# Kernel tuning notes

Hardware: AMD Instinct MI355X
Metric: run time of the kernel (lower is better)

Reference implementation:

```python
import math
import jax, jax.numpy as jnp
from jax import lax
import numpy as np

D_MODEL = 2048
BATCH = 16
SEQ = 256
DEPTH = 4
DEC_BATCH = 4
DEC_SEQ = 1024
PAST_LEN = 512

GRID_W = 64
N_MIXERS = 4
N_LAYERS_A = (DEPTH + N_MIXERS - 1) // N_MIXERS
N_LAYERS_B = (DEPTH + N_MIXERS - 2) // N_MIXERS
N_LAYERS_C = (DEPTH + N_MIXERS - 3) // N_MIXERS
N_LAYERS_D = (DEPTH + N_MIXERS - 4) // N_MIXERS
D_FF = 4 * D_MODEL
N_MOD = 6
RMS_EPS = 1e-6
ROPE_THETA = 10000.0
Q_BLOCK = 128

A_HEADS = 16
A_HALF_DIM = D_MODEL // A_HEADS // 2
A_V_DIM = 2 * A_HALF_DIM

B_HEADS = 8
B_DK = D_MODEL // 2 // B_HEADS
B_DV = D_MODEL // B_HEADS
B_CHUNK = 64
B_IN = 2 * B_HEADS * B_DK + 2 * B_HEADS * B_DV + 4 * B_HEADS

C_HEADS = 16
C_HEAD_DIM = D_MODEL // C_HEADS
NA_ROWS_MAX = 8
NA_COLS = 16
NA_QCOLS = 16
NA_KCOLS = 32

D_HEADS = 32
D_KV_HEADS = 8
D_GROUP = D_HEADS // D_KV_HEADS
D_HEAD_DIM = D_MODEL // D_HEADS
WINDOW = 128


def rmsnorm(x, g):
    xf = x.astype(jnp.float32)
    y = xf * lax.rsqrt(jnp.mean(xf * xf, axis=-1, keepdims=True) + RMS_EPS)
    return (y * g.astype(jnp.float32)).astype(x.dtype)


def adaln_in(x, g, shift, scale):
    return rmsnorm(x, g) * (1.0 + scale) + shift


def modulation(cvec, w, b):
    m = (jax.nn.silu(cvec) @ w + b)[:, None, :]
    return jnp.split(m, N_MOD, axis=-1)


def sqrelu_mlp(h, w1, w2):
    return jnp.square(jax.nn.relu(h @ w1)) @ w2


def rope_half(x, pos):
    half = x.shape[-1] // 2
    inv = ROPE_THETA ** (-jnp.arange(half, dtype=jnp.float32) / half)
    ang = pos.astype(jnp.float32)[:, None] * inv
    ang = ang.reshape((pos.shape[0],) + (1,) * (x.ndim - 3) + (half,))
    cos, sin = jnp.cos(ang).astype(x.dtype), jnp.sin(ang).astype(x.dtype)
    x1, x2 = x[..., :half], x[..., half:]
    return jnp.concatenate([x1 * cos - x2 * sin, x1 * sin + x2 * cos], axis=-1)


def axial_rope(x):
    t = jnp.arange(x.shape[1])
    d = x.shape[-1] // 2
    return jnp.concatenate([rope_half(x[..., :d], t // GRID_W), rope_half(x[..., d:], t % GRID_W)], axis=-1)


def map_query_blocks(fn, q):
    B, T = q.shape[:2]
    nb = T // Q_BLOCK
    qb = jnp.swapaxes(q.reshape((B, nb, Q_BLOCK) + q.shape[2:]), 0, 1)
    out = lax.map(fn, (qb, jnp.arange(nb)))
    return jnp.swapaxes(out, 0, 1).reshape((B, T) + out.shape[3:])


def softmax_attn_block(qb, k, v):
    s = jnp.einsum('bqhd,bkhd->bhqk', qb, k, preferred_element_type=jnp.float32) * (qb.shape[-1] ** -0.5)
    p = jax.nn.softmax(s, axis=-1)
    return jnp.einsum('bhqk,bkhd->bqhd', p.astype(v.dtype), v)


def diff_split(h, w_in):
    B, T, _ = h.shape
    q, k, v = jnp.split(h @ w_in, 3, axis=-1)
    return (q.reshape(B, T, A_HEADS, 2, A_HALF_DIM), k.reshape(B, T, A_HEADS, 2, A_HALF_DIM),
            v.reshape(B, T, A_HEADS, A_V_DIM))


def diff_lambda(lam_p, lam_init):
    lp = lam_p.astype(jnp.float32)
    return jnp.exp(jnp.sum(lp[0] * lp[1], -1)) - jnp.exp(jnp.sum(lp[2] * lp[3], -1)) + lam_init


def diff_core(qb, k, v, lam):
    s = jnp.einsum('bqhjd,bkhjd->bhjqk', qb, k, preferred_element_type=jnp.float32) * (A_HALF_DIM ** -0.5)
    p = jax.nn.softmax(s, axis=-1)
    a = p[:, :, 0] - lam[None, :, None, None] * p[:, :, 1]
    return jnp.einsum('bhqk,bkhd->bqhd', a.astype(v.dtype), v)


def diff_out(o, subln, lam_init, w_out):
    B, T = o.shape[:2]
    return (rmsnorm(o, subln) * (1.0 - lam_init)).reshape(B, T, -1) @ w_out


def diff_attn_context(h, w_in, w_out, lam_p, subln, lam_init):
    B, T, _ = h.shape
    q, k, v = diff_split(h, w_in)
    lam = diff_lambda(lam_p, lam_init)
    o = map_query_blocks(lambda a: diff_core(a[0], k, v, lam), q)
    return diff_out(o, subln, lam_init, w_out), k.reshape(B, T, A_HEADS, A_V_DIM), v


def diff_attn_latent(h, ck, cv, w_in, w_out, lam_p, subln, lam_init):
    B, T, _ = h.shape
    q, k, v = diff_split(h, w_in)
    q, k = axial_rope(q), axial_rope(k)
    kk = jnp.concatenate([ck.reshape(B, ck.shape[1], A_HEADS, 2, A_HALF_DIM).astype(k.dtype), k], axis=1)
    vv = jnp.concatenate([cv.astype(v.dtype), v], axis=1)
    lam = diff_lambda(lam_p, lam_init)
    o = map_query_blocks(lambda a: diff_core(a[0], kk, vv, lam), q)
    return diff_out(o, subln, lam_init, w_out)


def mlstm_chunked(q, k, v, ig, lf, C0, n0, m0):
    B, T = q.shape[:2]
    L = B_CHUNK
    nc = T // L

    def to_chunks(a):
        return jnp.swapaxes(a.reshape((B, nc, L) + a.shape[2:]), 0, 1)

    xs = (to_chunks(q), to_chunks(k), to_chunks(v), to_chunks(ig), to_chunks(lf))
    causal = jnp.tril(jnp.ones((L, L), dtype=bool))

    def step(carry, xc):
        C, n, m = carry
        qc, kc, vc, ic, fc = xc
        b = jnp.cumsum(fc, axis=1)
        dm = b[:, :, None, :] - b[:, None, :, :] + ic[:, None, :, :]
        dm = jnp.where(causal[None, :, :, None], dm, -jnp.inf)
        inter = b + m[:, None, :]
        m_t = jnp.maximum(inter, jnp.max(dm, axis=2))
        w = jnp.exp(dm - m_t[:, :, None, :])
        a_in = jnp.exp(inter - m_t)
        sw = jnp.einsum('bthd,bshd->btsh', qc, kc, preferred_element_type=jnp.float32) * w
        num = (jnp.einsum('btsh,bshv->bthv', sw, vc, preferred_element_type=jnp.float32)
               + a_in[..., None] * jnp.einsum('bhvd,bthd->bthv', C, qc, preferred_element_type=jnp.float32))
        den = jnp.sum(sw, axis=2) + a_in * jnp.einsum('bhd,bthd->bth', n, qc, preferred_element_type=jnp.float32)
        h = num / jnp.maximum(jnp.abs(den), jnp.exp(-m_t))[..., None]
        wl, al = w[:, -1], a_in[:, -1]
        C_new = al[..., None, None] * C + jnp.einsum('bsh,bshv,bshd->bhvd', wl, vc, kc, preferred_element_type=jnp.float32)
        n_new = al[..., None] * n + jnp.einsum('bsh,bshd->bhd', wl, kc, preferred_element_type=jnp.float32)
        return (C_new, n_new, m_t[:, -1]), h

    init = (C0.astype(jnp.float32), n0.astype(jnp.float32), m0.astype(jnp.float32))
    (C, n, m), hs = lax.scan(step, init, xs)
    hs = jnp.swapaxes(hs, 0, 1).reshape(B, T, B_HEADS, B_DV)
    return hs, C, n, m


def mlstm_proj(h, w_in, gate_bias):
    B, T, _ = h.shape
    qk, vd = B_HEADS * B_DK, B_HEADS * B_DV
    q, k, v, o, g = jnp.split(h @ w_in, [qk, 2 * qk, 2 * qk + vd, 2 * qk + 2 * vd], axis=-1)
    q = q.reshape(B, T, B_HEADS, B_DK) * (B_DK ** -0.5)
    k = k.reshape(B, T, B_HEADS, B_DK)
    v = v.reshape(B, T, B_HEADS, B_DV)
    g = g.astype(jnp.float32).reshape(B, T, 4, B_HEADS) + gate_bias.astype(jnp.float32)
    return q, k, v, o, g


def _rev(a, d):
    return a if d == 0 else jnp.flip(a, axis=1)


def mlstm_bidir(q, k, v, g, C0, n0, m0):
    hsum, Cs, ns, ms = 0.0, [], [], []
    for d in range(2):
        ig = g[:, :, 2 * d]
        lf = jax.nn.log_sigmoid(g[:, :, 2 * d + 1])
        hd, Cd, nd, md = mlstm_chunked(_rev(q, d), _rev(k, d), _rev(v, d), _rev(ig, d), _rev(lf, d),
                                       C0[:, d], n0[:, d], m0[:, d])
        hsum = hsum + _rev(hd, d)
        Cs.append(Cd); ns.append(nd); ms.append(md)
    return hsum, jnp.stack(Cs, axis=1), jnp.stack(ns, axis=1), jnp.stack(ms, axis=1)


def mlstm_out(hsum, o, norm_w, w_out):
    B, T = hsum.shape[:2]
    hn = rmsnorm(hsum.astype(o.dtype), norm_w.reshape(B_HEADS, B_DV))
    return (hn.reshape(B, T, -1) * jax.nn.sigmoid(o)) @ w_out


def mlstm_context(h, w_in, gate_bias, norm_w, w_out):
    B = h.shape[0]
    q, k, v, o, g = mlstm_proj(h, w_in, gate_bias)
    C0 = jnp.zeros((B, 2, B_HEADS, B_DV, B_DK), jnp.float32)
    n0 = jnp.zeros((B, 2, B_HEADS, B_DK), jnp.float32)
    m0 = jnp.zeros((B, 2, B_HEADS), jnp.float32)
    hsum, C, n, m = mlstm_bidir(q, k, v, g, C0, n0, m0)
    return mlstm_out(hsum, o, norm_w, w_out), C, n, m


def mlstm_latent(h, C0, n0, m0, w_in, gate_bias, norm_w, w_out):
    q, k, v, o, g = mlstm_proj(h, w_in, gate_bias)
    hsum, _, _, _ = mlstm_bidir(q, k, v, g, C0, n0, m0)
    return mlstm_out(hsum, o, norm_w, w_out)


def na_split(h, w_in):
    B, T, _ = h.shape
    q, k, v = jnp.split(h @ w_in, 3, axis=-1)
    return tuple(a.reshape(B, T, C_HEADS, C_HEAD_DIM) for a in (q, k, v))


def na_context(h, w_in, w_out):
    B, T, _ = h.shape
    q, k, v = na_split(h, w_in)
    o = map_query_blocks(lambda a: softmax_attn_block(a[0], k, v), q)
    return o.reshape(B, T, -1) @ w_out, k, v


def na_latent(h, ck, cv, w_in, w_out, rpb):
    B, T, _ = h.shape
    rows = T // GRID_W
    kh = min(NA_ROWS_MAX, rows)
    q, k, v = na_split(h, w_in)
    ck, cv = ck.astype(k.dtype), cv.astype(v.dtype)
    qg = q.reshape(B, rows, GRID_W, C_HEADS, C_HEAD_DIM)
# ... rest of the reference not shown
```

## Files before the change

kernel.hip:

```cpp
#include <hip/hip_runtime.h>
#include <cstdio>
#include <cstdint>
#include <cmath>
namespace pg8 {
#define PG8_LAS __attribute__((address_space(3)))
typedef unsigned short bf16_t;
typedef short bf16x8 __attribute__((ext_vector_type(8)));
typedef float f32x4 __attribute__((ext_vector_type(4)));
typedef unsigned u32x4 __attribute__((ext_vector_type(4)));
constexpr int BM = 256, BK = 64, HALF = 128, HTB = HALF * BK * 2  , STAGE_BYTES = 8 * HTB, NXCD = 8, WGM = 8;

__host__ __device__ __forceinline__ int lds_byte(int r, int c) { const int st = (r >> 4) * 2 + (c >> 5), rr = r & 15, cc = c & 31, ob = rr * 64 + cc * 2; return st * 1024 + (ob ^ (((ob >> 9) & 1) << 5)); }
__host__ __device__ __forceinline__ void stage_rc(int b, int& R, int& C) { const int st = b / 1024, sb = b % 1024, swz = sb ^ (((sb >> 9) & 1) << 5); R = (st >> 1) * 16 + swz / 64; C = (st & 1) * 32 + (swz % 64) / 2; }
__host__ __device__ __forceinline__ int perm32(int rho) { const int n = rho >> 4, i = rho & 15; return 8 * (i >> 2) + 4 * n + (i & 3); }

struct Unit { int pm, pn; };
struct Gemm { const bf16_t* A; const bf16_t* Bt; int M, N, K; };

struct StaticOrder {
    int nM, nN, nwg, G, c;
    __host__ __device__ void init(int M, int N, int G_, int c_) { nM = M / BM; nN = N / BM; nwg = nM * nN; G = G_; c = c_; }
    __host__ __device__ bool next(int i, Unit& u) const {
        const long L = (long)i * G + c; if (L >= nwg) return false;
        int wgid = (int)L; { const int q = nwg / NXCD, r = nwg % NXCD, xcd = wgid % NXCD, off = wgid / NXCD; wgid = (xcd < r ? xcd * (q + 1) : r * (q + 1) + (xcd - r) * q) + off; }
        const int nig = WGM * nN, gid = wgid / nig, fm = gid * WGM, gsz = (nM - fm) < WGM ? (nM - fm) : WGM;
        u.pm = fm + ((wgid % nig) % gsz); u.pn = (wgid % nig) / gsz; return true;
    }
    __device__ __forceinline__ void a_ready(const Unit&) const {}
    __device__ __forceinline__ void done(const Unit&) const {}
};

__device__ __forceinline__ unsigned cvt_pk_bf16(float lo, float hi) { unsigned r; asm volatile("v_cvt_pk_bf16_f32 %0, %1, %2" : "=v"(r) : "v"(lo), "v"(hi)); return r; }
typedef float f32x2 __attribute__((ext_vector_type(2)));

struct EpiF32 {
    static constexpr bool PERM = false, AFTER_DRAIN = false;
    float* C; int ldc;
    __device__ __forceinline__ void operator()(const f32x4 (&acc)[2][2][4][2], const Unit& u, int wr, int wc, int fr, int fq) const {
        const int row0 = u.pm * BM + wr * 64 + fr, col0 = u.pn * BM + wc * 32 + 4 * fq;
#pragma unroll
        for (int ai = 0; ai < 2; ++ai)
#pragma unroll
            for (int m = 0; m < 4; ++m) { float* rowp = C + (size_t)(row0 + ai * HALF + m * 16) * ldc + col0;
#pragma unroll
                for (int bj = 0; bj < 2; ++bj)
#pragma unroll
                    for (int n = 0; n < 2; ++n) *(f32x4*)(rowp + bj * HALF + n * 16) = acc[ai][bj][m][n]; }
    }
};
template <bool ACT> struct EpiBf16 {
    static constexpr bool PERM = true, AFTER_DRAIN = false;
    bf16_t* O; int ldc;
    __device__ __forceinline__ void operator()(const f32x4 (&acc)[2][2][4][2], const Unit& u, int wr, int wc, int fr, int fq) const {
        const int row0 = u.pm * BM + wr * 64 + fr, col0 = u.pn * BM + wc * 32 + 8 * fq;
#pragma unroll
        for (int ai = 0; ai < 2; ++ai)
#pragma unroll
            for (int m = 0; m < 4; ++m) { bf16_t* rowp = O + (size_t)(row0 + ai * HALF + m * 16) * ldc + col0;
#pragma unroll
                for (int bj = 0; bj < 2; ++bj) { f32x4 v0 = acc[ai][bj][m][0], v1 = acc[ai][bj][m][1];
#pragma unroll
                    for (int e = 0; e < 4; ++e) { if (ACT) { const float a = fmaxf(v0[e], 0.f), b = fmaxf(v1[e], 0.f); v0[e] = a * a; v1[e] = b * b; } }
                    u32x4 w; w.x = cvt_pk_bf16(v0[0], v0[1]); w.y = cvt_pk_bf16(v0[2], v0[3]); w.z = cvt_pk_bf16(v1[0], v1[1]); w.w = cvt_pk_bf16(v1[2], v1[3]);
                    *(u32x4*)(rowp + bj * HALF) = w; } }
    }
};
struct EpiInProj {
    static constexpr bool PERM = true, AFTER_DRAIN = false;
    bf16_t* O; int ldc;
    float* ck; float* cv;
    int kc0, vc0, kw;
    int rope_cols;
    const float* rtab;
    __device__ __forceinline__ void operator()(const f32x4 (&acc)[2][2][4][2], const Unit& u, int wr, int wc, int fr, int fq) const {
        const int row0 = u.pm * BM + wr * 64 + fr, colt = u.pn * BM, col0 = colt + wc * 32 + 8 * fq;
        float* cdst = nullptr; int ccol = 0;
        if (u.pm < 16 && ck != nullptr) {
            if (colt >= kc0 && colt < kc0 + kw) { cdst = ck; ccol = col0 - kc0; }
            else if (colt >= vc0 && colt < vc0 + kw) { cdst = cv; ccol = col0 - vc0; }
        }
        const bool rope = (u.pm >= 16) && (colt < rope_cols);
#pragma unroll
        for (int ai = 0; ai < 2; ++ai)
#pragma unroll
            for (int m = 0; m < 4; ++m) {
                const int row = row0 + ai * HALF + m * 16;
                bf16_t* rowp = O + (size_t)row * ldc + col0;
                int pos = 0; if (rope) { const int t = row & 1023; pos = (wc & 1) ? (t & 63) : (t >> 6); }
                const f32x4* tb = (const f32x4*)(rtab + (pos * 16 + 8 * (fq & 1)) * 2);
#pragma unroll
                for (int bj = 0; bj < 2; ++bj) { f32x4 v0 = acc[ai][bj][m][0], v1 = acc[ai][bj][m][1];
                    if (rope) {
                        const f32x4 t0 = tb[0], t1 = tb[1], t2 = tb[2], t3 = tb[3];
                        const float cs[8] = {t0[0], t0[2], t1[0], t1[2], t2[0], t2[2], t3[0], t3[2]};
                        const float sn[8] = {t0[1], t0[3], t1[1], t1[3], t2[1], t2[3], t3[1], t3[3]};
#pragma unroll
                        for (int e = 0; e < 4; ++e) {
                            const float a = v0[e], pa = __shfl_xor(a, 32), b = v1[e], pb = __shfl_xor(b, 32);
                            v0[e] = (fq < 2) ? a * cs[e] - pa * sn[e] : pa * sn[e] + a * cs[e];
                            v1[e] = (fq < 2) ? b * cs[4 + e] - pb * sn[4 + e] : pb * sn[4 + e] + b * cs[4 + e];
                        }
                    }
                    u32x4 w; w.x = cvt_pk_bf16(v0[0], v0[1]); w.y = cvt_pk_bf16(v0[2], v0[3]); w.z = cvt_pk_bf16(v1[0], v1[1]); w.w = cvt_pk_bf16(v1[2], v1[3]);
                    *(u32x4*)(rowp + bj * HALF) = w;
                    if (cdst) { float* cp = cdst + (size_t)row * kw + ccol + bj * HALF; *(f32x4*)cp = v0; *(f32x4*)(cp + 4) = v1; }
                } }
    }
};

template <class Epi, class Sched, bool ALIGN_EPI = false, bool SP2 = false>
__device__ __forceinline__ void gemm_phase(PG8_LAS unsigned char* lds, const Gemm g, const Sched& S, const Epi& E) {
    int tid_raw = threadIdx.x; asm volatile("" : "+v"(tid_raw));
    const int tid = tid_raw, wid = __builtin_amdgcn_readfirstlane(tid >> 6), lane = tid & 63, wr = wid >> 2, wc = wid & 3, fr = lane & 15, fq = lane >> 4;
    const int K = g.K, nt = K / BK;
    unsigned voffA[2], voffB[2];
#pragma unroll
    for (int i = 0; i < 2; ++i) { int R, C; stage_rc(tid * 16 + i * 8192, R, C); const int Rb = Epi::PERM ? ((R & ~31) + perm32(R & 31)) : R;
        voffA[i] = (unsigned)(R * K + C) * 2u; voffB[i] = (unsigned)(Rb * K + C) * 2u; }
    const size_t kstep = (size_t)(BK * 2);
    const size_t hstep = (size_t)HALF * K * 2;
    const size_t tstep = 2 * hstep;
    const unsigned ldsw = (unsigned)wid * 1024u;
    const int aoff = lds_byte(wr * 64 + fr, fq * 8), boff = lds_byte(wc * 32 + fr, fq * 8);
#define PG8_SA(b, h) (((b) * 2 + (h)) * HTB)
#define PG8_SB(b, h) ((4 + (b) * 2 + (h)) * HTB)
#define PG8_STAGE(bufoff, gbase, voff) do { _Pragma("unroll") for (int _i = 0; _i < 2; ++_i) \
        __builtin_amdgcn_global_load_lds((const unsigned*)((const char*)(gbase) + (voff)[_i]), (PG8_LAS unsigned*)(lds + (bufoff) + ldsw + _i * 8192), 16, 0, 0); } while (0)
#define PG8_LDA(dst, b, h) do { _Pragma("unroll") for (int m = 0; m < 4; ++m) _Pragma("unroll") for (int k = 0; k < 2; ++k) dst[m][k] = *(const PG8_LAS bf16x8*)(lds + PG8_SA(b, h) + aoff + m * 2048 + k * 1024); } while (0)
#define PG8_LDB(dst, b, h) do { _Pragma("unroll") for (int n = 0; n < 2; ++n) _Pragma("unroll") for (int k = 0; k < 2; ++k) dst[n][k] = *(const PG8_LAS bf16x8*)(lds + PG8_SB(b, h) + boff + n * 2048 + k * 1024); } while (0)
#define PG8_MMA(ai, bj, At, Bt) do { __builtin_amdgcn_s_setprio(1); _Pragma("unroll") for (int m = 0; m < 4; ++m) _Pragma("unroll") for (int n = 0; n < 2; ++n) _Pragma("unroll") for (int k = 0; k < 2; ++k) \
        acc[ai][bj][m][n] = __builtin_amdgcn_mfma_f32_16x16x32_bf16(Bt[n][k], At[m][k], acc[ai][bj][m][n], 0, 0, 0); __builtin_amdgcn_s_setprio(0); } while (0)
#define PG8_WAIT_V(n) asm volatile("s_waitcnt vmcnt(" #n ")" ::: "memory")
#define PG8_WAIT_L(n) asm volatile("s_waitcnt lgkmcnt(" #n ")" ::: "memory")
#define PG8_BAR __builtin_amdgcn_s_barrier()
#define PG8_SCHED __builtin_amdgcn_sched_barrier(0)
    Unit cur, nxt; int ui = 0;
    if (!S.next(0, cur)) return;
    f32x4 acc[2][2][4][2];
#pragma unroll
    for (int a = 0; a < 2; ++a)
#pragma unroll
        for (int b = 0; b < 2; ++b)
#pragma unroll
            for (int m = 0; m < 4; ++m)
#pragma unroll
                for (int n = 0; n < 2; ++n) acc[a][b][m][n] = (f32x4){0.f, 0.f, 0.f, 0.f};
    bf16x8 At[4][2], B0[2][2], B1[2][2];
    const char* cA = (const char*)g.A + (size_t)cur.pm * tstep; const char* cB = (const char*)g.Bt + (size_t)cur.pn * tstep;
    S.a_ready(cur);
    if constexpr (SP2) {
        PG8_STAGE(PG8_SB(0, 0), cB, voffB); PG8_STAGE(PG8_SB(0, 1), cB + hstep, voffB); PG8_STAGE(PG8_SA(0, 0), cA, voffA); PG8_STAGE(PG8_SA(0, 1), cA + hstep, voffA);
        if (wr == 1) PG8_BAR;
        PG8_WAIT_V(2); PG8_BAR;
        PG8_STAGE(PG8_SB(1, 0), cB + kstep, voffB); PG8_STAGE(PG8_SA(1, 0), cA + kstep, voffA); PG8_STAGE(PG8_SB(1, 1), cB + hstep + kstep, voffB);
        PG8_WAIT_V(6); PG8_BAR;
    } else {
        PG8_STAGE(PG8_SB(0, 0), cB, voffB); PG8_STAGE(PG8_SA(0, 0), cA, voffA); PG8_STAGE(PG8_SB(0, 1), cB + hstep, voffB); PG8_STAGE(PG8_SA(0, 1), cA + hstep, voffA);
        if (wr == 1) PG8_BAR;
        PG8_WAIT_V(4); PG8_BAR;
        PG8_STAGE(PG8_SB(1, 0), cB + kstep, voffB); PG8_STAGE(PG8_SA(1, 0), cA + kstep, voffA); PG8_STAGE(PG8_SB(1, 1), cB + hstep + kstep, voffB);
        PG8_WAIT_V(6); PG8_BAR;
    }
    for (;;) {
        const bool has_next = S.next(ui + 1, nxt);
        const char* nA = has_next ? (const char*)g.A + (size_t)nxt.pm * tstep : cA; const char* nB = has_next ? (const char*)g.Bt + (size_t)nxt.pn * tstep : cB;
        for (int t = 0; t < nt; t += 2) {
            const bool last = (t == nt - 2);
            const char* a1 = cA + (size_t)(t + 1) * kstep;
            const char* a2 = last ? nA : cA + (size_t)(t + 2) * kstep; const char* b2 = last ? nB : cB + (size_t)(t + 2) * kstep;
            const char* a3 = a2 + kstep; const char* b3 = b2 + kstep;
            if (last && has_next) S.a_ready(nxt);
            if constexpr (SP2) {
// ... 96 lines not shown
typedef float f32x2 __attribute__((ext_vector_type(2)));
typedef unsigned u32x4 __attribute__((ext_vector_type(4)));
typedef unsigned u32x2 __attribute__((ext_vector_type(2)));
typedef __bf16 bf16x2_t __attribute__((ext_vector_type(2)));
typedef LAS char* ldsp;

DI unsigned pk2(float lo, float hi) { f32x2 v = {lo, hi}; bf16x2_t b = __builtin_convertvector(v, bf16x2_t); return __builtin_bit_cast(unsigned, b); }
DI float bf2f(unsigned short v) { return __uint_as_float(((unsigned)v) << 16); }
DI float bflo(unsigned w) { return __uint_as_float(w << 16); }
DI float bfhi(unsigned w) { return __uint_as_float(w & 0xffff0000u); }
DI float ex2(float x) { return __builtin_amdgcn_exp2f(x); }
DI float wave_sum(float v) {
#pragma unroll
    for (int o = 1; o < 64; o <<= 1) v += __shfl_xor(v, o);
    return v;
}
DI float hmax(float x) { auto rr = __builtin_amdgcn_permlane32_swap(__float_as_uint(x), __float_as_uint(x), false, false); return fmaxf(__uint_as_float(rr[0]), __uint_as_float(rr[1])); }
DI float hsum(float x) { auto rr = __builtin_amdgcn_permlane32_swap(__float_as_uint(x), __float_as_uint(x), false, false); return __uint_as_float(rr[0]) + __uint_as_float(rr[1]); }
DI int crow(int r, int hi) { return (r & 3) + 8 * (r >> 2) + 4 * hi; }

#define XB_TMO      128
#define XB_XCNT(j)  (256  + 64 * (j))
#define XB_XSUB(j)  (1280 + 64 * (j))
#define XB_XGEN(j)  (2304 + 64 * (j))
#define XB_TOP      3328
#define XB_TOPGEN   3392
#define XCD_BAR_WORDS 3456
#define XB_SPIN_CAP (1u << 18)
__device__ __forceinline__ unsigned xb_ld(unsigned* p)              { return __hip_atomic_load(p, __ATOMIC_RELAXED, __HIP_MEMORY_SCOPE_AGENT); }
__device__ __forceinline__ unsigned xb_add(unsigned* p, unsigned v) { return __hip_atomic_fetch_add(p, v, __ATOMIC_RELAXED, __HIP_MEMORY_SCOPE_AGENT); }
__device__ __forceinline__ unsigned xb_xcc_id() { return (unsigned)__builtin_amdgcn_s_getreg((3 << 11) | 20) & 0xFu; }
#define XB_SPIN(cond, bar) do { unsigned _sp = 0; while (cond) { __builtin_amdgcn_s_sleep(1); \
    if ((++_sp & 255u) == 0u) { if (xb_ld(&(bar)[XB_TMO])) break; if (_sp > XB_SPIN_CAP) { atomicAdd(&(bar)[XB_TMO], 1u); break; } } } } while (0)
struct XcdBarrier { unsigned* bar; unsigned x; volatile LAS unsigned* st; };
__device__ __forceinline__ XcdBarrier xcd_barrier_post(unsigned* bar, volatile LAS unsigned* st) {
    XcdBarrier b; b.bar = bar; b.x = xb_xcc_id(); b.st = st;
    if (threadIdx.x == 0) (void)xb_add(&bar[XB_XCNT(b.x)], 1u);
    return b;
}
__device__ __forceinline__ void xcd_barrier_complete(unsigned* bar, unsigned x, unsigned& nloc, unsigned& nx) {
    const unsigned G = gridDim.x * gridDim.y * gridDim.z;
    unsigned sum, cnt, mine, sp = 0u;
    for (;;) {
        sum = 0u; cnt = 0u; mine = 0u;
#pragma unroll
        for (unsigned j = 0; j < 16; ++j) { const unsigned c = xb_ld(&bar[XB_XCNT(j)]); sum += c; cnt += (c > 0u) ? 1u : 0u; mine = (j == x) ? c : mine; }
        if (sum == G) break;
        __builtin_amdgcn_s_sleep(1);
        if ((++sp & 255u) == 0u) { if (xb_ld(&bar[XB_TMO])) break; if (sp > XB_SPIN_CAP) { atomicAdd(&bar[XB_TMO], 1u); break; } }
    }
    nloc = mine > 0u ? mine : 1u; nx = cnt > 0u ? cnt : 1u;
}
__device__ __forceinline__ void xcd_barrier(const XcdBarrier& b) {
    asm volatile("s_waitcnt vmcnt(0)" ::: "memory");
    __syncthreads();
    if (threadIdx.x == 0) {
        unsigned* bar = b.bar;
        __builtin_amdgcn_s_waitcnt(0);
        unsigned nloc = b.st[0], nx = b.st[1];
        if (nloc == 0u) { xcd_barrier_complete(bar, b.x, nloc, nx); b.st[0] = nloc; b.st[1] = nx; }
        const unsigned old = xb_add(&bar[XB_XSUB(b.x)], 1u);
        const unsigned gen = old / nloc;
        if (old + 1u == (gen + 1u) * nloc) {
            __builtin_amdgcn_fence(__ATOMIC_RELEASE, "agent");
            asm volatile("s_waitcnt vmcnt(0)" ::: "memory");
            const unsigned og = xb_add(&bar[XB_TOP], 1u);
            const unsigned tg = og / nx;
            if (og + 1u == (tg + 1u) * nx) xb_add(&bar[XB_TOPGEN], 1u);
            else XB_SPIN(xb_ld(&bar[XB_TOPGEN]) == tg, bar);
            __builtin_amdgcn_fence(__ATOMIC_ACQUIRE, "agent");
            xb_add(&bar[XB_XGEN(b.x)], 1u);
            asm volatile("s_waitcnt vmcnt(0)" ::: "memory");
        } else {
            XB_SPIN(xb_ld(&bar[XB_XGEN(b.x)]) == gen, bar);
            __builtin_amdgcn_fence(__ATOMIC_ACQUIRE, "agent");
            asm volatile("s_waitcnt vmcnt(0)" ::: "memory");
        }
    }
    __syncthreads();
}

struct Args { const float* in[32]; float* out; unsigned char* ws; int ph_lo, ph_hi; };

DI void transpose_item(const float* W, int K, int N, int ld, bf16* WT, LAS float* scr, int item, int lane) {
    const int nblk = N / 32, kb = item / nblk, nb = item % nblk, k0 = 64 * kb, n0 = 32 * nb;
    float v[32];
#pragma unroll
    for (int i = 0; i < 32; ++i) { const int kk = 2 * i + (lane >> 5); v[i] = W[(size_t)(k0 + kk) * ld + n0 + (lane & 31)]; }
#pragma unroll
    for (int i = 0; i < 32; ++i) { const int kk = 2 * i + (lane >> 5); scr[kk * 33 + (lane & 31)] = v[i]; }
    asm volatile("s_waitcnt lgkmcnt(0)" ::: "memory");
    const int c = lane & 7;
#pragma unroll
    for (int j = 0; j < 4; ++j) { const int n = (lane >> 3) + 8 * j; const LAS float* s = scr + (8 * c) * 33 + n;
        u32x4 o; o.x = pk2(s[0 * 33], s[1 * 33]); o.y = pk2(s[2 * 33], s[3 * 33]); o.z = pk2(s[4 * 33], s[5 * 33]); o.w = pk2(s[6 * 33], s[7 * 33]);
        *(u32x4*)(WT + (size_t)(n0 + n) * K + k0 + 8 * c) = o; }
    asm volatile("s_waitcnt lgkmcnt(0)" ::: "memory");
}
DI void cvt_flat(const float* src, bf16* dst, size_t n8, size_t gtid, size_t nthr) {
    for (size_t i = gtid; i < n8; i += nthr) { const f32x4 a = *(const f32x4*)(src + i * 8), b = *(const f32x4*)(src + i * 8 + 4);
        u32x4 o; o.x = pk2(a[0], a[1]); o.y = pk2(a[2], a[3]); o.z = pk2(b[0], b[1]); o.w = pk2(b[2], b[3]); *(u32x4*)(dst + i * 8) = o; }
}
DI float silu(float x) { return x / (1.f + __expf(-x)); }

DI void p0a_prologue(const Args& A, ldsp lds, int G, int bid, int tid) {
    const int lane = tid & 63, wave = tid >> 6;
    unsigned char* ws = A.ws;
    const int gw = bid * NWAVES + wave, NGW = G * NWAVES;
    LAS float* scr = (LAS float*)(lds + wave * 16384);
    constexpr int I_IN = (DM / 64) * (6144 / 32), I_OUT = (DM / 64) * (DM / 32), I_DIN = (DM / 64) * (3072 / 32), I_F1 = (DM / 64) * (DFF / 32), I_F2 = (DFF / 64) * (DM / 32);
    constexpr int NITEMS = 3 * I_IN + 4 * I_OUT + I_DIN + 4 * I_F1 + 4 * I_F2;
    for (int it = gw; it < NITEMS; it += NGW) {
        int r = it;
        if (r < I_IN) { transpose_item(A.in[18], DM, 6144, 6144, (bf16*)(ws + W_AIN), scr, r, lane); continue; } r -= I_IN;
        if (r < I_OUT) { transpose_item(A.in[19], DM, DM, DM, (bf16*)(ws + W_AOUT), scr, r, lane); continue; } r -= I_OUT;
        if (r < I_IN) { transpose_item(A.in[22], DM, 6144, 6176, (bf16*)(ws + W_BIN), scr, r, lane); continue; } r -= I_IN;
        if (r < I_OUT) { transpose_item(A.in[24], DM, DM, DM, (bf16*)(ws + W_BOUT), scr, r, lane); continue; } r -= I_OUT;
        if (r < I_IN) { transpose_item(A.in[26], DM, 6144, 6144, (bf16*)(ws + W_CIN), scr, r, lane); continue; } r -= I_IN;
        if (r < I_OUT) { transpose_item(A.in[27], DM, DM, DM, (bf16*)(ws + W_COUT), scr, r, lane); continue; } r -= I_OUT;
        if (r < I_DIN) { transpose_item(A.in[29], DM, 3072, 3072, (bf16*)(ws + W_DIN), scr, r, lane); continue; } r -= I_DIN;
        if (r < I_OUT) { transpose_item(A.in[30], DM, DM, DM, (bf16*)(ws + W_DOUT), scr, r, lane); continue; } r -= I_OUT;
        if (r < 4 * I_F1) { const int L = r / I_F1; r -= L * I_F1;
            transpose_item(A.in[16] + (size_t)L * DM * DFF, DM, DFF, DFF, (bf16*)(ws + W_FF1) + (size_t)L * DM * DFF, scr, r, lane); continue; } r -= 4 * I_F1;
        { const int L = r / I_F2; r -= L * I_F2;
            transpose_item(A.in[17] + (size_t)L * DM * DFF, DFF, DM, DM, (bf16*)(ws + W_FF2) + (size_t)L * DM * DFF, scr, r, lane); }
    }
    const size_t gtid = (size_t)bid * NTHR + tid, nthr = (size_t)G * NTHR;
    cvt_flat(A.in[2], (bf16*)(ws + WS_CAK), (size_t)4 * 512 * 2048 / 8, gtid, nthr);
    cvt_flat(A.in[3], (bf16*)(ws + WS_CAV), (size_t)4 * 512 * 2048 / 8, gtid, nthr);
    cvt_flat(A.in[7], (bf16*)(ws + WS_CCK), (size_t)4 * 512 * 2048 / 8, gtid, nthr);
    cvt_flat(A.in[8], (bf16*)(ws + WS_CCV), (size_t)4 * 512 * 2048 / 8, gtid, nthr);
    cvt_flat(A.in[9], (bf16*)(ws + WS_CDK), (size_t)4 * 512 * 512 / 8, gtid, nthr);
    cvt_flat(A.in[10], (bf16*)(ws + WS_CDV), (size_t)4 * 512 * 512 / 8, gtid, nthr);
    cvt_flat(A.in[4], (bf16*)(ws + WS_SC), (size_t)4 * 2 * 8 * 256 * 128 / 8, gtid, nthr);
    if (gtid < 1024) {
        const int pos = (int)gtid >> 4, i = (int)gtid & 15;
        double inv = 1.0; for (int k = 0; k < i; ++k) inv *= 0.5623413251903491;
        const double rev = (double)pos * inv * 0.15915494309189535;
        const double fr = rev - floor(rev);
        float* rt = (float*)(ws + WS_ROPE);
        rt[gtid * 2] = __builtin_amdgcn_cosf((float)fr); rt[gtid * 2 + 1] = __builtin_amdgcn_sinf((float)fr);
    }
    float* modp = (float*)(ws + WS_MODP);
    for (int un = gw; un < 4 * 48 * 8; un += NGW) {
        const int L = un / 384, rem = un % 384, cb = rem >> 3, ks = rem & 7;
        const float* wm = A.in[13] + ((size_t)L * DM + ks * 256) * NMODC + cb * 256 + lane * 4;
        f32x4 acc[5];
#pragma unroll
        for (int c = 0; c < 5; ++c) acc[c] = (f32x4){0.f, 0.f, 0.f, 0.f};
#pragma unroll 8
        for (int k = 0; k < 256; ++k) {
            const f32x4 w = *(const f32x4*)(wm + (size_t)k * NMODC);
            const int kk = ks * 256 + k;
            const float s0 = silu(A.in[12][kk]);
            acc[0] += w * s0;
#pragma unroll
            for (int c = 1; c < 5; ++c) { const float s = silu(A.in[11][(c - 1) * DM + kk]); acc[c] += w * s; }
        }
#pragma unroll
        for (int c = 0; c < 5; ++c) *(f32x4*)(modp + ((size_t)(L * 8 + ks) * 5 + c) * NMODC + cb * 256 + lane * 4) = acc[c];
    }
}
DI void p0b_modreduce(const Args& A, int G, int bid, int tid) {
    const float* modp = (const float*)(A.ws + WS_MODP); float* mod = (float*)(A.ws + WS_MOD);
    for (int i = bid * NTHR + tid; i < 4 * 5 * NMODC; i += G * NTHR) {
        const int L = i / (5 * NMODC), rem = i % (5 * NMODC), c = rem / NMODC, col = rem % NMODC;
        float s = A.in[14][L * NMODC + col];
#pragma unroll
        for (int ks = 0; ks < 8; ++ks) s += modp[((size_t)(L * 8 + ks) * 5 + c) * NMODC + col];
        mod[i] = s;
    }
}

struct RowP {
    const bf16* Y;
    int mod_gate;
    int Lg;
    int gpost;
    int has_next;
    int Ln;
    int gpre;
    int mod_shift;
    int do_gates;
    int dry;
};
DI void row_load(const Args& A, const RowP& P, int r, int lane, f32x4 (&x)[8], u32x2 (&yw)[8]) {
    const float* src = P.Y == nullptr ? (r < NCTX ? A.in[0] + (size_t)r * DM : A.in[1] + (size_t)(r - NCTX) * DM) : A.out + (size_t)r * DM;
#pragma unroll
    for (int j = 0; j < 8; ++j) x[j] = *(const f32x4*)(src + 4 * lane + 256 * j);
    if (P.Y != nullptr) {
#pragma unroll
        for (int j = 0; j < 8; ++j) yw[j] = *(const u32x2*)(P.Y + (size_t)r * DM + 4 * lane + 256 * j);
    }
}
DI void row_proc(const Args& A, const RowP& P, ldsp lds, int r, int slot, int lane, int wave, f32x4 (&x)[8], const u32x2 (&yw)[8]) {
    bf16* H = (bf16*)(A.ws + WS_H);
    float* Xw = P.dry ? (float*)(A.ws + WS_U) : A.out; bf16* Hw = P.dry ? (bf16*)(A.ws + WS_U + 64 * MiB) : H;
    const float* mod = (const float*)(A.ws + WS_MOD); const float* gn = A.in[15];
    const int cond = r < NCTX ? 0 : 1 + ((r - NCTX) >> 10);
    if (P.Y != nullptr) {
        f32x4 y[8]; float ss = 0.f;
#pragma unroll
        for (int j = 0; j < 8; ++j) { y[j] = (f32x4){bflo(yw[j].x), bfhi(yw[j].x), bflo(yw[j].y), bfhi(yw[j].y)}; ss += (y[j][0] * y[j][0] + y[j][1] * y[j][1]) + (y[j][2] * y[j][2] + y[j][3] * y[j][3]); }
        const float rs = 1.0f / sqrtf(wave_sum(ss) * (1.f / DM) + RMS_EPS);
        const float* gate = mod + ((size_t)(P.Lg * 5 + cond) * 6 + P.mod_gate) * DM; const float* gp = gn + (size_t)P.gpost * DM;
#pragma unroll
        for (int j = 0; j < 8; ++j) { const f32x4 gt = *(const f32x4*)(gate + 4 * lane + 256 * j), gg = *(const f32x4*)(gp + 4 * lane + 256 * j);
            x[j] = x[j] + gt * (y[j] * rs * gg); }
    }
// ... 640 lines not shown
        f32x16 acc[4];
#pragma unroll
        for (int nt = 0; nt < 4; ++nt)
#pragma unroll
            for (int r = 0; r < 16; ++r) acc[nt][r] = 0.f;
        float nacc = 0.f;
        const int aoff = (8 * h2 + tq) * B_PVB + (32 * wave + 16 * blk + 4 * tp) * 2;
        const int boff = (8 * h2 + tq) * B_PKB + (16 * blk + 4 * tp) * 2;
        bf16x8 kst[2], vst[4];
        { const bf16* kp = QKV + (size_t)rowbase * 6144 + 1024 + h * 128; const bf16* vp = QKV + (size_t)rowbase * 6144 + 2048 + h * 256;
          stage_ld<128>(kst, kp, 6144, tid); stage_ld<256>(vst, vp, 6144, tid); }
        for (int c = 0; c < 4; ++c) {
            ldsp kb = lds + (c & 1) * B_BUF; ldsp vb = kb + B_KBYTES;
#pragma unroll
            for (int i = 0; i < 4; ++i) { const int idx = tid + NTHR * i, rw = idx / 32; const float w = Wt[64 * c + rw];
                const u32x4 x = __builtin_bit_cast(u32x4, vst[i]); u32x4 y;
                y.x = pk2(bflo(x.x) * w, bfhi(x.x) * w); y.y = pk2(bflo(x.y) * w, bfhi(x.y) * w); y.z = pk2(bflo(x.z) * w, bfhi(x.z) * w); y.w = pk2(bflo(x.w) * w, bfhi(x.w) * w);
                vst[i] = __builtin_bit_cast(bf16x8, y); }
            stage_st<128>(kst, kb, B_PKB, tid); stage_st<256>(vst, vb, B_PVB, tid);
            __syncthreads();
            if (c + 1 < 4) { const bf16* kp = QKV + (size_t)(rowbase + 64 * (c + 1)) * 6144 + 1024 + h * 128; const bf16* vp = QKV + (size_t)(rowbase + 64 * (c + 1)) * 6144 + 2048 + h * 256;
                stage_ld<128>(kst, kp, 6144, tid); stage_ld<256>(vst, vp, 6144, tid); }
#pragma unroll
            for (int ks = 0; ks < 4; ++ks) {
                const s16x4 al = tr_read(vb + aoff + 16 * ks * B_PVB), ah = tr_read(vb + aoff + (16 * ks + 4) * B_PVB);
                const bf16x8 a = {al[0], al[1], al[2], al[3], ah[0], ah[1], ah[2], ah[3]};
#pragma unroll
                for (int nt = 0; nt < 4; ++nt) {
                    const s16x4 bl = tr_read(kb + boff + 16 * ks * B_PKB + 64 * nt), bh = tr_read(kb + boff + (16 * ks + 4) * B_PKB + 64 * nt);
                    const bf16x8 bb = {bl[0], bl[1], bl[2], bl[3], bh[0], bh[1], bh[2], bh[3]};
                    acc[nt] = MFMA32(a, bb, acc[nt]);
                }
            }
            if (tid < 128) {
#pragma unroll 8
                for (int s = 0; s < 64; ++s) nacc += Wt[64 * c + s] * bf2f(*(const LAS unsigned short*)(kb + s * B_PKB + tid * 2));
            }
        }
        float* oc = A.out + O_BC + ((size_t)((b * 2 + sd) * 8 + h) * 256) * 128;
#pragma unroll
        for (int nt = 0; nt < 4; ++nt)
#pragma unroll
            for (int r = 0; r < 16; ++r) oc[(size_t)(32 * wave + crow(r, h2)) * 128 + 32 * nt + r32] = acc[nt][r];
        if (tid < 128) A.out[O_BN + ((b * 2 + sd) * 8 + h) * 128 + tid] = nacc;
        if (tid == 0) A.out[O_BM + (b * 2 + sd) * 8 + h] = GT + MT;
        __syncthreads();
    }
#endif
}

constexpr int N_PHASES = 3 + 7 * NLAYER;
#define PH(b) ((MASK >> (b)) & 1)
#ifndef DUPMASK
#define DUPMASK 0
#endif
#define DUP(b) (((DUPMASK >> (b)) & 1) ? 2 : 1)
template <int MASK> __global__ void __launch_bounds__(NTHR, 2) fwd_kernel(Args args) {
    extern __shared__ __attribute__((aligned(16))) unsigned char lds_raw[];
    ldsp lds = (ldsp)lds_raw;
    const int tid0 = threadIdx.x, bid = blockIdx.x, G = gridDim.x;
#define TIDL() ({ int t_ = threadIdx.x; asm volatile("" : "+v"(t_)); t_; })
    const int tid = tid0;
    volatile LAS unsigned* MISC = (volatile LAS unsigned*)(lds + MISC_OFF);
    for (int u = tid; u < 64; u += NTHR) MISC[u] = 0u;
    __syncthreads();
    const int lo = args.ph_lo, hi = args.ph_hi;
    unsigned* ctl = (unsigned*)(args.ws + WS_CTL);
    XcdBarrier bar; bar.bar = ctl + CW_BAR; bar.x = 0; bar.st = nullptr;
    const bool multi = (hi - lo) > 1;
    if (multi) bar = xcd_barrier_post(ctl + CW_BAR, MISC + 8);
#define IN(k) (lo <= (k) && (k) < hi)
#define SEAM(k) do { if (IN(k) && IN((k) + 1)) xcd_barrier(bar); } while (0)
    unsigned char* ws = args.ws;
    bf16* Hb = (bf16*)(ws + WS_H); bf16* QKVb = (bf16*)(ws + WS_QKV); bf16* Ob = (bf16*)(ws + WS_O); bf16* Yb = (bf16*)(ws + WS_Y); bf16* Ub = (bf16*)(ws + WS_U);

    if (DUP(12) == 2 && multi) { for (int rep = 0; rep < 32; ++rep) xcd_barrier(bar); }
    if (PH(0) && IN(0)) { for (int rep = 0; rep < DUP(0); ++rep) { p0a_prologue(args, lds, G, bid, TIDL()); __syncthreads(); } } SEAM(0);
    if (PH(1) && IN(1)) { p0b_modreduce(args, G, bid, TIDL()); } SEAM(1);
    if (PH(2) && IN(2)) { RowP P; P.Y = nullptr; P.mod_gate = 0; P.Lg = 0; P.gpost = 0; P.has_next = 1; P.Ln = 0; P.gpre = 0; P.mod_shift = 0; P.do_gates = 0; P.dry = 0; row_phase(args, P, lds, G, bid, TIDL()); } SEAM(2);

    for (int L = 0; L < NLAYER; ++L) {
        const int base = 3 + 7 * L;
        if (PH(3) && IN(base)) {
            pg8::EpiInProj E; E.O = QKVb; E.rtab = (const float*)(ws + WS_ROPE);
            const bf16* Wt; int N;
            if (L == 0)      { Wt = (const bf16*)(ws + W_AIN); N = 6144; E.ck = args.out + O_AK; E.cv = args.out + O_AV; E.kc0 = 2048; E.vc0 = 4096; E.kw = 2048; E.rope_cols = 4096; }
            else if (L == 1) { Wt = (const bf16*)(ws + W_BIN); N = 6144; E.ck = nullptr; E.cv = nullptr; E.kc0 = 0; E.vc0 = 0; E.kw = 0; E.rope_cols = 0; }
            else if (L == 2) { Wt = (const bf16*)(ws + W_CIN); N = 6144; E.ck = args.out + O_CK; E.cv = args.out + O_CV; E.kc0 = 2048; E.vc0 = 4096; E.kw = 2048; E.rope_cols = 0; }
            else             { Wt = (const bf16*)(ws + W_DIN); N = 3072; E.ck = args.out + O_DK; E.cv = args.out + O_DV; E.kc0 = 2048; E.vc0 = 2560; E.kw = 512; E.rope_cols = 2560; }
            E.ldc = N;
            pg8::Gemm g{Hb, Wt, NTOK, N, DM}; pg8::StaticOrder S; S.init(NTOK, N, G, bid);
            for (int rep = 0; rep < DUP(3); ++rep) { pg8::gemm_phase<pg8::EpiInProj, pg8::StaticOrder, false, true>((LAS unsigned char*)lds, g, S, E); __syncthreads(); }
        }
        SEAM(base);
        if (IN(base + 1)) { for (int rep = 0; rep < DUP(4 + L); ++rep) {
            if (PH(4) && L == 0) phaseA(args, lds, G, bid, TIDL());
            if (PH(5) && L == 1) phaseB(args, lds, G, bid, TIDL());
            if (PH(6) && L == 2) phaseC(args, lds, G, bid, TIDL());
            if (PH(7) && L == 3) phaseD(args, lds, G, bid, TIDL());
        } }
        SEAM(base + 1);
        if (PH(8) && IN(base + 2)) {
            const size_t wo = L == 0 ? W_AOUT : (L == 1 ? W_BOUT : (L == 2 ? W_COUT : W_DOUT));
            pg8::Gemm g{Ob, (const bf16*)(ws + wo), NTOK, DM, DM}; pg8::StaticOrder S; S.init(NTOK, DM, G, bid);
            pg8::EpiBf16<false> E{Yb, DM};
            for (int rep = 0; rep < DUP(8); ++rep) { pg8::gemm_phase<pg8::EpiBf16<false>, pg8::StaticOrder, true, true>((LAS unsigned char*)lds, g, S, E); __syncthreads(); }
        }
        SEAM(base + 2);
        if (PH(2) && IN(base + 3)) { RowP P; P.Y = Yb; P.mod_gate = 2; P.Lg = L; P.gpost = L * 4 + 1; P.has_next = 1; P.Ln = L; P.gpre = L * 4 + 2; P.mod_shift = 3; P.do_gates = 0; P.dry = 1; if (DUP(2) == 2) { row_phase(args, P, lds, G, bid, TIDL()); __syncthreads(); } P.dry = 0; row_phase(args, P, lds, G, bid, TIDL()); }
        SEAM(base + 3);
        if (PH(9) && IN(base + 4)) {
            pg8::Gemm g{Hb, (const bf16*)(ws + W_FF1) + (size_t)L * DM * DFF, NTOK, DFF, DM}; pg8::StaticOrder S; S.init(NTOK, DFF, G, bid);
            pg8::EpiBf16<true> E{Ub, DFF};
            for (int rep = 0; rep < DUP(9); ++rep) { pg8::gemm_phase<pg8::EpiBf16<true>, pg8::StaticOrder, false, true>((LAS unsigned char*)lds, g, S, E); __syncthreads(); }
        }
        SEAM(base + 4);
        if (PH(10) && IN(base + 5)) {
            pg8::Gemm g{Ub, (const bf16*)(ws + W_FF2) + (size_t)L * DM * DFF, NTOK, DM, DFF}; pg8::StaticOrder S; S.init(NTOK, DM, G, bid);
            pg8::EpiBf16<false> E{Yb, DM};
            for (int rep = 0; rep < DUP(10); ++rep) { pg8::gemm_phase<pg8::EpiBf16<false>, pg8::StaticOrder, true, true>((LAS unsigned char*)lds, g, S, E); __syncthreads(); }
        }
        SEAM(base + 5);
        if (PH(2) && IN(base + 6)) { RowP P; P.Y = Yb; P.mod_gate = 5; P.Lg = L; P.gpost = L * 4 + 3; P.has_next = (L + 1 < NLAYER); P.Ln = L + 1; P.gpre = (L + 1) * 4; P.mod_shift = 0; P.do_gates = (L + 1 == 1); P.dry = 1; if (DUP(2) == 2) { row_phase(args, P, lds, G, bid, TIDL()); __syncthreads(); } P.dry = 0; row_phase(args, P, lds, G, bid, TIDL()); }
        SEAM(base + 6);
    }
#undef IN
#undef SEAM
}

#ifndef FULLMASK
#define FULLMASK 0xFFFF
#endif
#ifndef MK_PER_PHASE
#define MK_PER_PHASE 0
#endif
template <int MASK> static int setup_kernel() {
    if (hipFuncSetAttribute((const void*)fwd_kernel<MASK>, hipFuncAttributeMaxDynamicSharedMemorySize, LDS_BYTES) != hipSuccess) { fprintf(stderr, "kernel_launch: hipFuncSetAttribute failed (mask %x)\n", MASK); return -1; }
    return 0;
}
template <int MASK> static void launch_range(const Args& a, int grid, hipStream_t stream) { hipLaunchKernelGGL(fwd_kernel<MASK>, dim3(grid), dim3(NTHR), LDS_BYTES, stream, a); }
extern "C" void kernel_launch(void* const* d_in, const int* in_sizes, int n_in, void* d_out, int out_size, void* d_ws, size_t ws_size, hipStream_t stream) {
    static int grid = 0;
    if (grid == 0) {
        if (n_in != 32 || out_size != (int)O_END || ws_size < WS_END) { fprintf(stderr, "kernel_launch: unexpected shapes: n_in %d out %d ws %zu (need %zu)\n", n_in, out_size, ws_size, (size_t)WS_END); grid = -1; return; }
        int dev = 0, cus = 0;
        if (hipGetDevice(&dev) != hipSuccess || hipDeviceGetAttribute(&cus, hipDeviceAttributeMultiprocessorCount, dev) != hipSuccess) { grid = -1; return; }
#if MK_PER_PHASE
        if (setup_kernel<1>() || setup_kernel<2>() || setup_kernel<4>() || setup_kernel<8>() || setup_kernel<16>() || setup_kernel<32>() || setup_kernel<64>() || setup_kernel<128>() || setup_kernel<256>() || setup_kernel<512>() || setup_kernel<1024>()) { grid = -1; return; }
#else
        if (setup_kernel<FULLMASK>()) { grid = -1; return; }
#endif
        (void)hipGetLastError();
        grid = cus;
    }
    if (grid < 0) return;
    (void)hipMemsetAsync((char*)d_ws + WS_CTL, 0, CTL_ZERO_BYTES, stream);
    Args a{};
    for (int i = 0; i < 32; ++i) a.in[i] = (const float*)d_in[i];
    a.out = (float*)d_out; a.ws = (unsigned char*)d_ws;
#if MK_PER_PHASE
    for (int p = 0; p < N_PHASES; ++p) {
        a.ph_lo = p; a.ph_hi = p + 1;
        if (p == 0) launch_range<1>(a, grid, stream);
        else if (p == 1) launch_range<2>(a, grid, stream);
        else if (p == 2) launch_range<4>(a, grid, stream);
        else { const int L = (p - 3) / 7, k = (p - 3) % 7;
            if (k == 0) launch_range<8>(a, grid, stream);
            else if (k == 1) { if (L == 0) launch_range<16>(a, grid, stream); else if (L == 1) launch_range<32>(a, grid, stream); else if (L == 2) launch_range<64>(a, grid, stream); else launch_range<128>(a, grid, stream); }
            else if (k == 2) launch_range<256>(a, grid, stream);
            else if (k == 3 || k == 6) launch_range<4>(a, grid, stream);
            else if (k == 4) launch_range<512>(a, grid, stream);
            else launch_range<1024>(a, grid, stream);
        }
    }
#else
    a.ph_lo = 0; a.ph_hi = N_PHASES; launch_range<FULLMASK>(a, grid, stream);
#endif
    const hipError_t le = hipPeekAtLastError();
    if (le != hipSuccess) fprintf(stderr, "kernel_launch: launch failed: %s\n", hipGetErrorName(le));
}
```

Measured before the change: 4.029 ms.

## Stage RoPE table in LDS, shrink GEMM group width, trim control memset

The in-projection epilogue now reads the RoPE cos/sin table from LDS, past the GEMM stage buffers, instead of global memory. The table is copied in for layers 0 and 3. The GEMM workgroup grouping width WGM drops from 8 to 4, which changes tile scheduling and L2 reuse. The weight-transpose loop is split into decode, load and store helpers without changing the work done, and the per-launch control memset now clears only the barrier words. The LDS region used for the table must not overlap other live data, and zeroing fewer control words assumes the rest need no reset.

```diff
diff --git a/kernel.hip b/kernel.hip
--- a/kernel.hip
+++ b/kernel.hip
@@ -8,7 +8,7 @@
 typedef short bf16x8 __attribute__((ext_vector_type(8)));
 typedef float f32x4 __attribute__((ext_vector_type(4)));
 typedef unsigned u32x4 __attribute__((ext_vector_type(4)));
-constexpr int BM = 256, BK = 64, HALF = 128, HTB = HALF * BK * 2  , STAGE_BYTES = 8 * HTB, NXCD = 8, WGM = 8;
+constexpr int BM = 256, BK = 64, HALF = 128, HTB = HALF * BK * 2  , STAGE_BYTES = 8 * HTB, NXCD = 8, WGM = 4;
 
 __host__ __device__ __forceinline__ int lds_byte(int r, int c) { const int st = (r >> 4) * 2 + (c >> 5), rr = r & 15, cc = c & 31, ob = rr * 64 + cc * 2; return st * 1024 + (ob ^ (((ob >> 9) & 1) << 5)); }
 __host__ __device__ __forceinline__ void stage_rc(int b, int& R, int& C) { const int st = b / 1024, sb = b % 1024, swz = sb ^ (((sb >> 9) & 1) << 5); R = (st >> 1) * 16 + swz / 64; C = (st & 1) * 32 + (swz % 64) / 2; }
@@ -71,7 +71,7 @@
     float* ck; float* cv;
     int kc0, vc0, kw;
     int rope_cols;
-    const float* rtab;
+    const PG8_LAS float* rtab;
     __device__ __forceinline__ void operator()(const f32x4 (&acc)[2][2][4][2], const Unit& u, int wr, int wc, int fr, int fq) const {
         const int row0 = u.pm * BM + wr * 64 + fr, colt = u.pn * BM, col0 = colt + wc * 32 + 8 * fq;
         float* cdst = nullptr; int ccol = 0;
@@ -87,7 +87,7 @@
                 const int row = row0 + ai * HALF + m * 16;
                 bf16_t* rowp = O + (size_t)row * ldc + col0;
                 int pos = 0; if (rope) { const int t = row & 1023; pos = (wc & 1) ? (t & 63) : (t >> 6); }
-                const f32x4* tb = (const f32x4*)(rtab + (pos * 16 + 8 * (fq & 1)) * 2);
+                const PG8_LAS f32x4* tb = (const PG8_LAS f32x4*)(rtab + (pos * 16 + 8 * (fq & 1)) * 2);
 #pragma unroll
                 for (int bj = 0; bj < 2; ++bj) { f32x4 v0 = acc[ai][bj][m][0], v1 = acc[ai][bj][m][1];
                     if (rope) {
@@ -350,11 +350,13 @@
 
 struct Args { const float* in[32]; float* out; unsigned char* ws; int ph_lo, ph_hi; };
 
-DI void transpose_item(const float* W, int K, int N, int ld, bf16* WT, LAS float* scr, int item, int lane) {
-    const int nblk = N / 32, kb = item / nblk, nb = item % nblk, k0 = 64 * kb, n0 = 32 * nb;
-    float v[32];
-#pragma unroll
-    for (int i = 0; i < 32; ++i) { const int kk = 2 * i + (lane >> 5); v[i] = W[(size_t)(k0 + kk) * ld + n0 + (lane & 31)]; }
+struct TrItem { const float* W; bf16* WT; int K, ld, k0, n0; };
+DI void tr_set(TrItem& t, const float* W, int K, int N, int ld, bf16* WT, int item) { const int nblk = N / 32, kb = item / nblk, nb = item % nblk; t.W = W; t.WT = WT; t.K = K; t.ld = ld; t.k0 = 64 * kb; t.n0 = 32 * nb; }
+DI void tr_load(const TrItem& t, int lane, float (&v)[32]) {
+#pragma unroll
+    for (int i = 0; i < 32; ++i) { const int kk = 2 * i + (lane >> 5); v[i] = t.W[(size_t)(t.k0 + kk) * t.ld + t.n0 + (lane & 31)]; }
+}
+DI void tr_store(const TrItem& t, LAS float* scr, int lane, const float (&v)[32]) {
 #pragma unroll
     for (int i = 0; i < 32; ++i) { const int kk = 2 * i + (lane >> 5); scr[kk * 33 + (lane & 31)] = v[i]; }
     asm volatile("s_waitcnt lgkmcnt(0)" ::: "memory");
@@ -362,7 +364,7 @@
 #pragma unroll
     for (int j = 0; j < 4; ++j) { const int n = (lane >> 3) + 8 * j; const LAS float* s = scr + (8 * c) * 33 + n;
         u32x4 o; o.x = pk2(s[0 * 33], s[1 * 33]); o.y = pk2(s[2 * 33], s[3 * 33]); o.z = pk2(s[4 * 33], s[5 * 33]); o.w = pk2(s[6 * 33], s[7 * 33]);
-        *(u32x4*)(WT + (size_t)(n0 + n) * K + k0 + 8 * c) = o; }
+        *(u32x4*)(t.WT + (size_t)(t.n0 + n) * t.K + t.k0 + 8 * c) = o; }
     asm volatile("s_waitcnt lgkmcnt(0)" ::: "memory");
 }
 DI void cvt_flat(const float* src, bf16* dst, size_t n8, size_t gtid, size_t nthr) {
@@ -378,21 +380,20 @@
     LAS float* scr = (LAS float*)(lds + wave * 16384);
     constexpr int I_IN = (DM / 64) * (6144 / 32), I_OUT = (DM / 64) * (DM / 32), I_DIN = (DM / 64) * (3072 / 32), I_F1 = (DM / 64) * (DFF / 32), I_F2 = (DFF / 64) * (DM / 32);
     constexpr int NITEMS = 3 * I_IN + 4 * I_OUT + I_DIN + 4 * I_F1 + 4 * I_F2;
-    for (int it = gw; it < NITEMS; it += NGW) {
-        int r = it;
-        if (r < I_IN) { transpose_item(A.in[18], DM, 6144, 6144, (bf16*)(ws + W_AIN), scr, r, lane); continue; } r -= I_IN;
-        if (r < I_OUT) { transpose_item(A.in[19], DM, DM, DM, (bf16*)(ws + W_AOUT), scr, r, lane); continue; } r -= I_OUT;
-        if (r < I_IN) { transpose_item(A.in[22], DM, 6144, 6176, (bf16*)(ws + W_BIN), scr, r, lane); continue; } r -= I_IN;
-        if (r < I_OUT) { transpose_item(A.in[24], DM, DM, DM, (bf16*)(ws + W_BOUT), scr, r, lane); continue; } r -= I_OUT;
-        if (r < I_IN) { transpose_item(A.in[26], DM, 6144, 6144, (bf16*)(ws + W_CIN), scr, r, lane); continue; } r -= I_IN;
-        if (r < I_OUT) { transpose_item(A.in[27], DM, DM, DM, (bf16*)(ws + W_COUT), scr, r, lane); continue; } r -= I_OUT;
-        if (r < I_DIN) { transpose_item(A.in[29], DM, 3072, 3072, (bf16*)(ws + W_DIN), scr, r, lane); continue; } r -= I_DIN;
-        if (r < I_OUT) { transpose_item(A.in[30], DM, DM, DM, (bf16*)(ws + W_DOUT), scr, r, lane); continue; } r -= I_OUT;
-        if (r < 4 * I_F1) { const int L = r / I_F1; r -= L * I_F1;
-            transpose_item(A.in[16] + (size_t)L * DM * DFF, DM, DFF, DFF, (bf16*)(ws + W_FF1) + (size_t)L * DM * DFF, scr, r, lane); continue; } r -= 4 * I_F1;
-        { const int L = r / I_F2; r -= L * I_F2;
-            transpose_item(A.in[17] + (size_t)L * DM * DFF, DFF, DM, DM, (bf16*)(ws + W_FF2) + (size_t)L * DM * DFF, scr, r, lane); }
-    }
+    auto decode = [&](int it, TrItem& t) {
+        int r = it; unsigned char* w = ws;
+        if (r < I_IN) { tr_set(t, A.in[18], DM, 6144, 6144, (bf16*)(w + W_AIN), r); return; } r -= I_IN;
+        if (r < I_OUT) { tr_set(t, A.in[19], DM, DM, DM, (bf16*)(w + W_AOUT), r); return; } r -= I_OUT;
+        if (r < I_IN) { tr_set(t, A.in[22], DM, 6144, 6176, (bf16*)(w + W_BIN), r); return; } r -= I_IN;
+        if (r < I_OUT) { tr_set(t, A.in[24], DM, DM, DM, (bf16*)(w + W_BOUT), r); return; } r -= I_OUT;
+        if (r < I_IN) { tr_set(t, A.in[26], DM, 6144, 6144, (bf16*)(w + W_CIN), r); return; } r -= I_IN;
+        if (r < I_OUT) { tr_set(t, A.in[27], DM, DM, DM, (bf16*)(w + W_COUT), r); return; } r -= I_OUT;
+        if (r < I_DIN) { tr_set(t, A.in[29], DM, 3072, 3072, (bf16*)(w + W_DIN), r); return; } r -= I_DIN;
+        if (r < I_OUT) { tr_set(t, A.in[30], DM, DM, DM, (bf16*)(w + W_DOUT), r); return; } r -= I_OUT;
+        if (r < 4 * I_F1) { const int L = r / I_F1; r -= L * I_F1; tr_set(t, A.in[16] + (size_t)L * DM * DFF, DM, DFF, DFF, (bf16*)(w + W_FF1) + (size_t)L * DM * DFF, r); return; } r -= 4 * I_F1;
+        { const int L = r / I_F2; r -= L * I_F2; tr_set(t, A.in[17] + (size_t)L * DM * DFF, DFF, DM, DM, (bf16*)(w + W_FF2) + (size_t)L * DM * DFF, r); }
+    };
+    for (int it = gw; it < NITEMS; it += NGW) { TrItem cur; float va[32]; decode(it, cur); tr_load(cur, lane, va); tr_store(cur, scr, lane, va); }
     const size_t gtid = (size_t)bid * NTHR + tid, nthr = (size_t)G * NTHR;
     cvt_flat(A.in[2], (bf16*)(ws + WS_CAK), (size_t)4 * 512 * 2048 / 8, gtid, nthr);
     cvt_flat(A.in[3], (bf16*)(ws + WS_CAV), (size_t)4 * 512 * 2048 / 8, gtid, nthr);
@@ -1199,7 +1200,8 @@
     for (int L = 0; L < NLAYER; ++L) {
         const int base = 3 + 7 * L;
         if (PH(3) && IN(base)) {
-            pg8::EpiInProj E; E.O = QKVb; E.rtab = (const float*)(ws + WS_ROPE);
+            pg8::EpiInProj E; E.O = QKVb; E.rtab = (const LAS float*)(lds + pg8::STAGE_BYTES);
+            if (L == 0 || L == 3) { const int t_ = TIDL(); for (int i = t_; i < 2048; i += NTHR) ((LAS float*)(lds + pg8::STAGE_BYTES))[i] = ((const float*)(ws + WS_ROPE))[i]; __syncthreads(); }
             const bf16* Wt; int N;
             if (L == 0)      { Wt = (const bf16*)(ws + W_AIN); N = 6144; E.ck = args.out + O_AK; E.cv = args.out + O_AV; E.kc0 = 2048; E.vc0 = 4096; E.kw = 2048; E.rope_cols = 4096; }
             else if (L == 1) { Wt = (const bf16*)(ws + W_BIN); N = 6144; E.ck = nullptr; E.cv = nullptr; E.kc0 = 0; E.vc0 = 0; E.kw = 0; E.rope_cols = 0; }
@@ -1271,7 +1273,7 @@
         grid = cus;
     }
     if (grid < 0) return;
-    (void)hipMemsetAsync((char*)d_ws + WS_CTL, 0, CTL_ZERO_BYTES, stream);
+    (void)hipMemsetAsync((char*)d_ws + WS_CTL, 0, (CW_BAR + XCD_BAR_WORDS) * 4, stream);
     Args a{};
     for (int i = 0; i < 32; ++i) a.in[i] = (const float*)d_in[i];
     a.out = (float*)d_out; a.ws = (unsigned char*)d_ws;
```

Result: no change. 3.989 ms (-1.0%).
